# Optimization experiments

Hardware: AMD Instinct MI355X
Metric: run time of the kernel (lower is better)

The kernel has to match this reference:

```python
import jax, jax.numpy as jnp
from jax import lax

D_MODEL = 1024
BATCH = 16
SEQ = 2048
DEPTH = 4

GRID_W = 64
CTX_LEN = 256
N_MIXERS = 3
Q_BLOCK = 128
ROPE_THETA = 10000.0
LN_EPS = 1e-5
RMS_EPS = 1e-6
D_FF = 4 * D_MODEL

MLA_HEADS = 8
MLA_Q_RANK = 512
MLA_KV_RANK = 256
MLA_NOPE = 128
MLA_ROPE = 64
MLA_V = 128

NA_HEADS = 16
NA_HEAD_DIM = D_MODEL // NA_HEADS
NA_WIN_ROWS = 8
NA_WIN_COLS = 16

GQA_HEAD_DIM = 128
GQA_Q_HEADS = D_MODEL // GQA_HEAD_DIM
GQA_KV_HEADS = GQA_Q_HEADS // 4
GQA_GROUP = GQA_Q_HEADS // GQA_KV_HEADS


def _layer_norm(x, g, b):
    xf = x.astype(jnp.float32)
    mu = jnp.mean(xf, -1, keepdims=True)
    var = jnp.mean(jnp.square(xf - mu), -1, keepdims=True)
    return ((xf - mu) * lax.rsqrt(var + LN_EPS) * g + b).astype(x.dtype)


def _rms_norm(x, g):
    xf = x.astype(jnp.float32)
    return (xf * lax.rsqrt(jnp.mean(xf * xf, -1, keepdims=True) + RMS_EPS) * g).astype(x.dtype)


def _rope_1d(x, pos):
    half = x.shape[-1] // 2
    freqs = ROPE_THETA ** (-jnp.arange(half, dtype=jnp.float32) / half)
    ang = pos.astype(jnp.float32)[:, None, None] * freqs
    cos, sin = jnp.cos(ang), jnp.sin(ang)
    xf = x.astype(jnp.float32)
    x1, x2 = xf[..., :half], xf[..., half:]
    return jnp.concatenate([x1 * cos - x2 * sin, x1 * sin + x2 * cos], -1).astype(x.dtype)


def _rope_2d(x, rows, cols):
    h = x.shape[-1] // 2
    return jnp.concatenate([_rope_1d(x[..., :h], rows), _rope_1d(x[..., h:], cols)], -1)


def _grid_positions(s):
    t = jnp.arange(s, dtype=jnp.int32)
    return t // GRID_W, t % GRID_W


def _block_attention(q, k, v, scale):
    b, sq, hk, g, dk = q.shape
    nb = sq // Q_BLOCK
    qb = q.reshape(b, nb, Q_BLOCK, hk, g, dk).transpose(1, 0, 2, 3, 4, 5)

    def step(qi):
        s = jnp.einsum('bqhgd,bkhd->bhgqk', qi, k).astype(jnp.float32) * scale
        p = jax.nn.softmax(s, axis=-1).astype(v.dtype)
        return jnp.einsum('bhgqk,bkhd->bqhgd', p, v)

    o = lax.map(step, qb)
    return o.transpose(1, 0, 2, 3, 4, 5).reshape(b, sq, hk * g * v.shape[-1])


def _mla_q(h, w_dq, q_norm, w_uq, rows, cols):
    b, s, _ = h.shape
    q = (_rms_norm(h @ w_dq, q_norm) @ w_uq).reshape(b, s, MLA_HEADS, MLA_NOPE + MLA_ROPE)
    q_nope, q_pe = q[..., :MLA_NOPE], q[..., MLA_NOPE:]
    if rows is not None:
        q_pe = _rope_2d(q_pe, rows, cols)
    return jnp.concatenate([q_nope, q_pe], -1)


def _mla_kv(h, w_dkv, kv_norm, w_ukv, rows, cols):
    b, s, _ = h.shape
    ckv = h @ w_dkv
    c_kv, k_pe = ckv[..., :MLA_KV_RANK], ckv[..., MLA_KV_RANK:]
    kv = (_rms_norm(c_kv, kv_norm) @ w_ukv).reshape(b, s, MLA_HEADS, MLA_NOPE + MLA_V)
    k_nope, v = kv[..., :MLA_NOPE], kv[..., MLA_NOPE:]
    k_pe = k_pe[:, :, None, :]
    if rows is not None:
        k_pe = _rope_2d(k_pe, rows, cols)
    k = jnp.concatenate([k_nope, jnp.broadcast_to(k_pe, (b, s, MLA_HEADS, MLA_ROPE))], -1)
    return k, v


def _mla_mixer(h, hc, w_dq, q_norm, w_uq, w_dkv, kv_norm, w_ukv, w_o, need_ctx):
    rows, cols = _grid_positions(h.shape[1])
    scale = (MLA_NOPE + MLA_ROPE) ** -0.5
    q = _mla_q(h, w_dq, q_norm, w_uq, rows, cols)
    k, v = _mla_kv(h, w_dkv, kv_norm, w_ukv, rows, cols)
    kc, vc = _mla_kv(hc, w_dkv, kv_norm, w_ukv, None, None)
    k_all = jnp.concatenate([kc, k], 1)
    v_all = jnp.concatenate([vc, v], 1)
    out = _block_attention(q[:, :, :, None], k_all, v_all, scale) @ w_o
    out_c = None
    if need_ctx:
        qc = _mla_q(hc, w_dq, q_norm, w_uq, None, None)
        out_c = _block_attention(qc[:, :, :, None], kc, vc, scale) @ w_o
    return out, out_c


def _na_mixer(h, hc, w_qkv, b_qkv, rpb, w_o, need_ctx):
    b, s, _ = h.shape
    n_rows = s // GRID_W
    kr = min(NA_WIN_ROWS, n_rows)
    scale = NA_HEAD_DIM ** -0.5

    def proj(t):
        qkv = (t @ w_qkv + b_qkv).reshape(t.shape[0], t.shape[1], 3, NA_HEADS, NA_HEAD_DIM)
        return qkv[:, :, 0], qkv[:, :, 1], qkv[:, :, 2]

    q, k, v = proj(h)
    qc, kc, vc = proj(hc)
    grid = (b, n_rows, GRID_W, NA_HEADS, NA_HEAD_DIM)
    q_grid, k_grid, v_grid = q.reshape(grid), k.reshape(grid), v.reshape(grid)

    r_idx = jnp.arange(n_rows, dtype=jnp.int32)
    row_start = jnp.clip(r_idx - kr // 2, 0, n_rows - kr)
    c_idx = jnp.arange(GRID_W, dtype=jnp.int32)
    col_start = jnp.clip(c_idx - NA_WIN_COLS // 2, 0, GRID_W - NA_WIN_COLS)
    col_valid = (c_idx[None, :] >= col_start[:, None]) & (c_idx[None, :] < col_start[:, None] + NA_WIN_COLS)
    mask = jnp.tile(col_valid, (1, kr))
    dc = jnp.clip(c_idx[None, :] - c_idx[:, None] + NA_WIN_COLS - 1, 0, 2 * NA_WIN_COLS - 2)
    rpb_cols = rpb[:, :, dc]

    def row_step(args):
        r, rs = args
        q_row = lax.dynamic_index_in_dim(q_grid, r, axis=1, keepdims=False)
        k_strip = lax.dynamic_slice_in_dim(k_grid, rs, kr, axis=1).reshape(b, kr * GRID_W, NA_HEADS, NA_HEAD_DIM)
        v_strip = lax.dynamic_slice_in_dim(v_grid, rs, kr, axis=1).reshape(b, kr * GRID_W, NA_HEADS, NA_HEAD_DIM)
        dr = rs + jnp.arange(kr, dtype=jnp.int32) - r + NA_WIN_ROWS - 1
        bias = jnp.take(rpb_cols, dr, axis=1).transpose(0, 2, 1, 3).reshape(NA_HEADS, GRID_W, kr * GRID_W)
        s_lat = jnp.einsum('bqhd,bkhd->bhqk', q_row, k_strip).astype(jnp.float32) * scale + bias
        s_lat = jnp.where(mask, s_lat, -jnp.inf)
        s_ctx = jnp.einsum('bqhd,bkhd->bhqk', q_row, kc).astype(jnp.float32) * scale
        p = jax.nn.softmax(jnp.concatenate([s_ctx, s_lat], -1), axis=-1).astype(v.dtype)
        return jnp.einsum('bhqk,bkhd->bqhd', p, jnp.concatenate([vc, v_strip], 1))

    o = lax.map(row_step, (r_idx, row_start))
    out = o.transpose(1, 0, 2, 3, 4).reshape(b, s, NA_HEADS * NA_HEAD_DIM) @ w_o
    out_c = None
    if need_ctx:
        out_c = _block_attention(qc[:, :, :, None], kc, vc, scale) @ w_o
    return out, out_c


def _gqa_proj(t, w_qkv, q_norm, k_norm, rows, cols):
    bb, ss, _ = t.shape
    nq = GQA_Q_HEADS * GQA_HEAD_DIM
    nk = GQA_KV_HEADS * GQA_HEAD_DIM
    qkv = t @ w_qkv
    q = _rms_norm(qkv[..., :nq].reshape(bb, ss, GQA_Q_HEADS, GQA_HEAD_DIM), q_norm)
    k = _rms_norm(qkv[..., nq:nq + nk].reshape(bb, ss, GQA_KV_HEADS, GQA_HEAD_DIM), k_norm)
    v = qkv[..., nq + nk:].reshape(bb, ss, GQA_KV_HEADS, GQA_HEAD_DIM)
    if rows is not None:
        q = _rope_2d(q, rows, cols)
        k = _rope_2d(k, rows, cols)
    return q.reshape(bb, ss, GQA_KV_HEADS, GQA_GROUP, GQA_HEAD_DIM), k, v


def _gqa_mixer(h, hc, w_qkv, q_norm, k_norm, w_o, need_ctx):
    rows, cols = _grid_positions(h.shape[1])
    scale = GQA_HEAD_DIM ** -0.5
    q, k, v = _gqa_proj(h, w_qkv, q_norm, k_norm, rows, cols)
    qc, kc, vc = _gqa_proj(hc, w_qkv, q_norm, k_norm, None, None)
    out = _block_attention(q, jnp.concatenate([kc, k], 1), jnp.concatenate([vc, v], 1), scale) @ w_o
    out_c = None
    if need_ctx:
        out_c = _block_attention(qc, kc, vc, scale) @ w_o
    return out, out_c


def _mlp(h, w1, w2):
    return jnp.square(jax.nn.relu(h @ w1)) @ w2


def setup_inputs(seed: int = 0) -> dict:
    key = jax.random.key(seed)
    ks = iter(jax.random.split(key, 32))
    beta = (8.0 * DEPTH) ** -0.25
    n_a = len(range(0, DEPTH, N_MIXERS))
    n_b = len(range(1, DEPTH, N_MIXERS))
    n_c = len(range(2, DEPTH, N_MIXERS))
    D = D_MODEL

    def nrm(shape, s=1.0):
        return jax.random.normal(next(ks), shape, jnp.float32) * s

    def w(shape, fan_in, g=1.0):
        return nrm(shape, g * fan_in ** -0.5)

    def gain(shape):
        return 1.0 + nrm(shape, 0.05)

    return {
        "x": nrm((BATCH, SEQ, D)),
        "c": nrm((BATCH, D)),
        "ctx": nrm((BATCH, CTX_LEN, D)),
        "c_ctx": nrm((D,)),
        "ada_w": w((DEPTH, D, 6 * D), D),
        "ada_b": nrm((DEPTH, 6 * D), 0.02),
        "ln1_g": gain((DEPTH, D)),
        "ln1_b": nrm((DEPTH, D), 0.02),
        "ln2_g": gain((DEPTH, D)),
        "ln2_b": nrm((DEPTH, D), 0.02),
        "mlp_w1": w((DEPTH, D, D_FF), D),
        "mlp_w2": w((DEPTH, D_FF, D), D_FF, beta),
        "mla_w_dq": w((n_a, D, MLA_Q_RANK), D),
        "mla_q_norm": gain((n_a, MLA_Q_RANK)),
        "mla_w_uq": w((n_a, MLA_Q_RANK, MLA_HEADS * (MLA_NOPE + MLA_ROPE)), MLA_Q_RANK),
        "mla_w_dkv": w((n_a, D, MLA_KV_RANK + MLA_ROPE), D),
        "mla_kv_norm": gain((n_a, MLA_KV_RANK)),
        "mla_w_ukv": w((n_a, MLA_KV_RANK, MLA_HEADS * (MLA_NOPE + MLA_V)), MLA_KV_RANK),
        "mla_w_o": w((n_a, MLA_HEADS * MLA_V, D), MLA_HEADS * MLA_V, beta),
        "na_w_qkv": w((n_b, D, 3 * NA_HEADS * NA_HEAD_DIM), D),
        "na_b_qkv": nrm((n_b, 3 * NA_HEADS * NA_HEAD_DIM), 0.02),
        "na_rpb": nrm((n_b, NA_HEADS, 2 * NA_WIN_ROWS - 1, 2 * NA_WIN_COLS - 1), 0.1),
        "na_w_o": w((n_b, NA_HEADS * NA_HEAD_DIM, D), NA_HEADS * NA_HEAD_DIM, beta),
        "gqa_w_qkv": w((n_c, D, (GQA_Q_HEADS + 2 * GQA_KV_HEADS) * GQA_HEAD_DIM), D),
        "gqa_q_norm": gain((n_c, GQA_HEAD_DIM)),
        "gqa_k_norm": gain((n_c, GQA_HEAD_DIM)),
        "gqa_w_o": w((n_c, GQA_Q_HEADS * GQA_HEAD_DIM, D), GQA_Q_HEADS * GQA_HEAD_DIM, beta),
    }


def reference(x, c, ctx, c_ctx, ada_w, ada_b, ln1_g, ln1_b, ln2_g, ln2_b, mlp_w1, mlp_w2,
              mla_w_dq, mla_q_norm, mla_w_uq, mla_w_dkv, mla_kv_norm, mla_w_ukv, mla_w_o,
              na_w_qkv, na_b_qkv, na_rpb, na_w_o,
              gqa_w_qkv, gqa_q_norm, gqa_k_norm, gqa_w_o):
    alpha = (2.0 * DEPTH) ** 0.25
    for i in range(DEPTH):
        kind, j = i % N_MIXERS, i // N_MIXERS
        need_ctx = i < DEPTH - 1
        mod = (jax.nn.silu(c) @ ada_w[i] + ada_b[i])[:, None, :]
        mod_c = jax.nn.silu(c_ctx) @ ada_w[i] + ada_b[i]
        sh1, sc1, g1, sh2, sc2, g2 = jnp.split(mod, 6, axis=-1)
        csh1, csc1, cg1, csh2, csc2, cg2 = jnp.split(mod_c, 6, axis=-1)

        h = x * (1 + sc1) + sh1
        hc = ctx * (1 + csc1) + csh1
        if kind == 0:
            y, yc = _mla_mixer(h, hc, mla_w_dq[j], mla_q_norm[j], mla_w_uq[j], mla_w_dkv[j],
                               mla_kv_norm[j], mla_w_ukv[j], mla_w_o[j], need_ctx)
        elif kind == 1:
            y, yc = _na_mixer(h, hc, na_w_qkv[j], na_b_qkv[j], na_rpb[j], na_w_o[j], need_ctx)
        else:
            y, yc = _gqa_mixer(h, hc, gqa_w_qkv[j], gqa_q_norm[j], gqa_k_norm[j], gqa_w_o[j], need_ctx)
        x = _layer_norm(alpha * x + g1 * y, ln1_g[i], ln1_b[i])
# ... rest of the reference not shown
```

## Files before the change

### kernel.hip

```cpp
#include <hip/hip_runtime.h>
#include <hip/hip_cooperative_groups.h>
#include <cstdio>
#include <cstdint>
namespace cg = cooperative_groups;
namespace pg8 {
#define PG8_LAS __attribute__((address_space(3)))
typedef unsigned short bf16_t;
typedef short bf16x8 __attribute__((ext_vector_type(8)));
typedef float f32x4 __attribute__((ext_vector_type(4)));
typedef unsigned u32x4 __attribute__((ext_vector_type(4)));
constexpr int BM = 256, BK = 64, HALF = 128, HTB = HALF * BK * 2  , STAGE_BYTES = 8 * HTB, NXCD = 8, WGM = 8;

__host__ __device__ __forceinline__ int lds_byte(int r, int c) { const int st = (r >> 4) * 2 + (c >> 5), rr = r & 15, cc = c & 31, ob = rr * 64 + cc * 2; return st * 1024 + (ob ^ (((ob >> 9) & 1) << 5)); }
__host__ __device__ __forceinline__ void stage_rc(int b, int& R, int& C) { const int st = b / 1024, sb = b % 1024, swz = sb ^ (((sb >> 9) & 1) << 5); R = (st >> 1) * 16 + swz / 64; C = (st & 1) * 32 + (swz % 64) / 2; }
__host__ __device__ __forceinline__ int perm32(int rho) { const int n = rho >> 4, i = rho & 15; return 8 * (i >> 2) + 4 * n + (i & 3); }

struct Unit { int pm, pn; };
struct Gemm { const bf16_t* A; int lda; const bf16_t* Bt; int M, N, K; };

struct StaticOrder {
    int nM, nN, nwg, G, c;
    __host__ __device__ void init(int M, int N, int G_, int c_) { nM = M / BM; nN = N / BM; nwg = nM * nN; G = G_; c = c_; }
    __host__ __device__ bool next(int i, Unit& u) const {
        const long L = (long)i * G + c; if (L >= nwg) return false;
// ... 14 lines not shown
    bf16_t* O; int ldc; const float* bias; int act;
    __device__ __forceinline__ void operator()(const f32x4 (&acc)[2][2][4][2], const Unit& u, int wr, int wc, int fr, int fq) const {
        const int row0 = u.pm * BM + wr * 64 + fr; const int col0 = u.pn * BM + wc * 32 + 8 * fq;
        f32x4 bv[2][2];
#pragma unroll
        for (int bj = 0; bj < 2; ++bj)
#pragma unroll
            for (int n = 0; n < 2; ++n) bv[bj][n] = bias ? *(const f32x4*)(bias + col0 + bj * HALF + 4 * n) : (f32x4){0.f, 0.f, 0.f, 0.f};
#pragma unroll
        for (int ai = 0; ai < 2; ++ai)
#pragma unroll
            for (int m = 0; m < 4; ++m) { bf16_t* rowp = O + (size_t)(row0 + ai * HALF + m * 16) * ldc + col0;
#pragma unroll
                for (int bj = 0; bj < 2; ++bj) { f32x4 v0 = acc[ai][bj][m][0] + bv[bj][0], v1 = acc[ai][bj][m][1] + bv[bj][1];
                    if (act) {
#pragma unroll
                        for (int j = 0; j < 4; ++j) { float a = v0[j] > 0.f ? v0[j] : 0.f, b = v1[j] > 0.f ? v1[j] : 0.f; v0[j] = a * a; v1[j] = b * b; } }
                    u32x4 w; w.x = cvt_pk_bf16(v0[0], v0[1]); w.y = cvt_pk_bf16(v0[2], v0[3]); w.z = cvt_pk_bf16(v1[0], v1[1]); w.w = cvt_pk_bf16(v1[2], v1[3]);
                    *(u32x4*)(rowp + bj * HALF) = w; } }
    }
};
struct EpiResid {
    static constexpr bool PERM = false, AFTER_DRAIN = false;
    float* xlat; float* xctx; const float* gate; float alpha;
    __device__ __forceinline__ void operator()(const f32x4 (&acc)[2][2][4][2], const Unit& u, int wr, int wc, int fr, int fq) const {
        const int col0 = u.pn * BM + wc * 32 + 4 * fq;
        const int midx = u.pm < 128 ? (u.pm >> 3) : 16;
        float* xb = u.pm < 128 ? xlat + (size_t)u.pm * BM * 1024 : xctx + (size_t)(u.pm - 128) * BM * 1024;
        const float* gp = gate + (size_t)midx * 6144 + col0;
        f32x4 gv[2][2];
#pragma unroll
        for (int bj = 0; bj < 2; ++bj)
#pragma unroll
            for (int n = 0; n < 2; ++n) gv[bj][n] = *(const f32x4*)(gp + bj * HALF + n * 16);
#pragma unroll
        for (int ai = 0; ai < 2; ++ai)
#pragma unroll
            for (int m = 0; m < 4; ++m) { float* rowp = xb + (size_t)(wr * 64 + fr + ai * HALF + m * 16) * 1024 + col0;
#pragma unroll
                for (int bj = 0; bj < 2; ++bj)
#pragma unroll
                    for (int n = 0; n < 2; ++n) { f32x4* p = (f32x4*)(rowp + bj * HALF + n * 16); const f32x4 x = *p; *p = x * alpha + gv[bj][n] * acc[ai][bj][m][n]; } }
    }
};
template <class Epi, class Sched, bool ALIGN_EPI = false, bool SP2 = false>
__device__ __forceinline__ void gemm_phase(PG8_LAS unsigned char* lds, const Gemm g, const Sched& S, const Epi& E) {
    int tid_o = threadIdx.x; asm volatile("" : "+v"(tid_o));
    const int tid = tid_o, wid = __builtin_amdgcn_readfirstlane(tid >> 6), lane = tid & 63, wr = wid >> 2, wc = wid & 3, fr = lane & 15, fq = lane >> 4;
    const int K = g.K, nt = K / BK;
    unsigned voffA[2], voffB[2];
#pragma unroll
    for (int i = 0; i < 2; ++i) { int R, C; stage_rc(tid * 16 + i * 8192, R, C); const int Rb = Epi::PERM ? ((R & ~31) + perm32(R & 31)) : R;
        voffA[i] = (unsigned)(R * g.lda + C) * 2u; voffB[i] = (unsigned)(Rb * K + C) * 2u; }
    const size_t kstep = (size_t)(BK * 2);
    const size_t hstep = (size_t)HALF * K * 2, hstepA = (size_t)HALF * g.lda * 2;
    const size_t tstep = 2 * hstep, tstepA = 2 * hstepA;
    const unsigned ldsw = (unsigned)wid * 1024u;
    const int aoff = lds_byte(wr * 64 + fr, fq * 8), boff = lds_byte(wc * 32 + fr, fq * 8);
#define PG8_SA(b, h) (((b) * 2 + (h)) * HTB)
#define PG8_SB(b, h) ((4 + (b) * 2 + (h)) * HTB)
#define PG8_STAGE(bufoff, gbase, voff) do { _Pragma("unroll") for (int _i = 0; _i < 2; ++_i) \
        __builtin_amdgcn_global_load_lds((const unsigned*)((const char*)(gbase) + (voff)[_i]), (PG8_LAS unsigned*)(lds + (bufoff) + ldsw + _i * 8192), 16, 0, 0); } while (0)
#define PG8_LDA(dst, b, h) do { _Pragma("unroll") for (int m = 0; m < 4; ++m) _Pragma("unroll") for (int k = 0; k < 2; ++k) dst[m][k] = *(const PG8_LAS bf16x8*)(lds + PG8_SA(b, h) + aoff + m * 2048 + k * 1024); } while (0)
#define PG8_LDB(dst, b, h) do { _Pragma("unroll") for (int n = 0; n < 2; ++n) _Pragma("unroll") for (int k = 0; k < 2; ++k) dst[n][k] = *(const PG8_LAS bf16x8*)(lds + PG8_SB(b, h) + boff + n * 2048 + k * 1024); } while (0)
#define PG8_MMA(ai, bj, At, Bt) do { __builtin_amdgcn_s_setprio(1); _Pragma("unroll") for (int m = 0; m < 4; ++m) _Pragma("unroll") for (int n = 0; n < 2; ++n) _Pragma("unroll") for (int k = 0; k < 2; ++k) \
// ... 100 lines not shown
#define LAS __attribute__((address_space(3)))
typedef unsigned short bf16;
typedef short bf16x8 __attribute__((ext_vector_type(8)));
typedef short s16x4 __attribute__((ext_vector_type(4)));
typedef float f32x4 __attribute__((ext_vector_type(4)));
typedef float f32x16 __attribute__((ext_vector_type(16)));
typedef unsigned u32x4 __attribute__((ext_vector_type(4)));
typedef unsigned u32x2 __attribute__((ext_vector_type(2)));

constexpr int DM = 1024, NB = 16, SEQ = 2048, CTX = 256, DFF = 4096;
constexpr int MLAT = NB * SEQ, MCTX = NB * CTX, MTOT = MLAT + MCTX;
constexpr int NWAVES = 8, NTHR = 512;
constexpr float LN_EPS = 1e-5f, RMS_EPS = 1e-6f, LOG2E = 1.4426950408889634f, L2THETA = 13.287712379549449f;
constexpr size_t MiB = 1u << 20, MEL = 1u << 20;
constexpr size_t W_MLP = 0;
constexpr size_t W_MLA = 32 * MEL;
constexpr size_t W_MLA_STRIDE = 3 * MEL + MEL / 4;
constexpr size_t W_NA = W_MLA + 2 * W_MLA_STRIDE;
constexpr size_t W_GQA = W_NA + 4 * MEL;
constexpr size_t W_END = W_GQA + 2 * MEL + MEL / 2;
constexpr size_t WS_MOD = 90 * MiB, WS_XCTX = 92 * MiB, WS_HA = 108 * MiB, WS_SCR = 180 * MiB, WS_END = 504 * MiB;
static_assert(W_END * 2 == 90 * MiB, "weights");
constexpr int LDS_BYTES = 147456;

__device__ __forceinline__ float bf2f(unsigned short b) { return __uint_as_float((unsigned)b << 16); }
__device__ __forceinline__ unsigned pk2(float lo, float hi) { return pg8::cvt_pk_bf16(lo, hi); }
__device__ __forceinline__ float wave_sum(float v) {
#pragma unroll
    for (int o = 1; o < 64; o <<= 1) v += __shfl_xor(v, o);
    return v;
}

__device__ __forceinline__ void transpose_item(const float* W, int N, bf16* WT, int ldt, int row_off, LAS float* scr, int item, int lane) {
    const int nblk = N / 32, kb = item / nblk, nb = item % nblk, k0 = 64 * kb, n0 = 32 * nb;
#pragma unroll 8
    for (int i = 0; i < 32; ++i) { const int kk = 2 * i + (lane >> 5); scr[kk * 33 + (lane & 31)] = W[(size_t)(k0 + kk) * N + n0 + (lane & 31)]; }
    asm volatile("s_waitcnt lgkmcnt(0)" ::: "memory");
    const int c = lane & 7;
#pragma unroll
    for (int j = 0; j < 4; ++j) { const int n = (lane >> 3) + 8 * j; const LAS float* s = scr + (8 * c) * 33 + n;
        u32x4 o; o.x = pk2(s[0 * 33], s[1 * 33]); o.y = pk2(s[2 * 33], s[3 * 33]); o.z = pk2(s[4 * 33], s[5 * 33]); o.w = pk2(s[6 * 33], s[7 * 33]);
        *(u32x4*)(WT + (size_t)(row_off + n0 + n) * ldt + k0 + 8 * c) = o; }
    asm volatile("s_waitcnt lgkmcnt(0)" ::: "memory");
}

struct Args { const float* in[27]; float* out; unsigned char* ws; };
// ... 36 lines not shown
    __syncthreads();
    LAS float* scr = (LAS float*)(lds + wid * 16384);
    const int gw = blockIdx.x * NWAVES + wid, NGW = G * NWAVES;
    for (int mi = 0; mi < 22; ++mi) {
        const float* src; int K, N, ldt, roff; bf16* dst;
        if (mi < 8) { const int l = mi >> 1; if (mi & 1) { src = a.in[11] + (size_t)l * 4 * MEL; K = 4096; N = 1024; dst = Wb + W_MLP + (size_t)l * 8 * MEL + 4 * MEL; } else { src = a.in[10] + (size_t)l * 4 * MEL; K = 1024; N = 4096; dst = Wb + W_MLP + (size_t)l * 8 * MEL; } ldt = K; roff = 0; }
        else if (mi < 18) { const int j = (mi - 8) / 5, w = (mi - 8) % 5; bf16* base = Wb + W_MLA + j * W_MLA_STRIDE;
            if (w == 0) { src = a.in[12] + (size_t)j * 1024 * 512; K = 1024; N = 512; dst = base; ldt = 1024; roff = 0; }
            else if (w == 1) { src = a.in[15] + (size_t)j * 1024 * 320; K = 1024; N = 320; dst = base; ldt = 1024; roff = 512; }
            else if (w == 2) { src = a.in[14] + (size_t)j * 512 * 1536; K = 512; N = 1536; dst = base + MEL; ldt = 512; roff = 0; }
            else if (w == 3) { src = a.in[17] + (size_t)j * 256 * 2048; K = 256; N = 2048; dst = base + MEL + 3 * MEL / 4; ldt = 256; roff = 0; }
            else { src = a.in[18] + (size_t)j * MEL; K = 1024; N = 1024; dst = base + 2 * MEL + MEL / 4; ldt = 1024; roff = 0; } }
        else if (mi == 18) { src = a.in[19]; K = 1024; N = 3072; dst = Wb + W_NA; ldt = 1024; roff = 0; }
        else if (mi == 19) { src = a.in[22]; K = 1024; N = 1024; dst = Wb + W_NA + 3 * MEL; ldt = 1024; roff = 0; }
        else if (mi == 20) { src = a.in[23]; K = 1024; N = 1536; dst = Wb + W_GQA; ldt = 1024; roff = 0; }
        else { src = a.in[26]; K = 1024; N = 1024; dst = Wb + W_GQA + MEL + MEL / 2; ldt = 1024; roff = 0; }
        const int nitems = (K / 64) * (N / 32);
        for (int it = gw; it < nitems; it += NGW) transpose_item(src, N, dst, ldt, roff, scr, it, lane);
    }
    for (int j = 0; j < 2; ++j) { u32x4* z = (u32x4*)(Wb + W_MLA + j * W_MLA_STRIDE + (size_t)832 * 1024); const int n16 = 192 * 1024 * 2 / 16;
        for (int i = blockIdx.x * NTHR + tid; i < n16; i += G * NTHR) z[i] = (u32x4){0u, 0u, 0u, 0u}; }
}

__device__ __forceinline__ void rowpass(const float* slat, const float* sctx, float* xlat, float* xctx, bool do_ln, const float* lg, const float* lb,
                                        const float* modl, int sc_off, int sh_off, bool write_ha, bf16* HA, int nrows, int lane, int wid, int G) {
    const int gw = blockIdx.x * NWAVES + wid, NGW = G * NWAVES;
    for (int row = gw; row < nrows; row += NGW) {
        const bool lat = row < MLAT;
        const float* sp = lat ? slat + (size_t)row * DM : sctx + (size_t)(row - MLAT) * DM;
        float* xp = lat ? xlat + (size_t)row * DM : xctx + (size_t)(row - MLAT) * DM;
        f32x4 v[4];
#pragma unroll
        for (int j = 0; j < 4; ++j) v[j] = *(const f32x4*)(sp + (64 * j + lane) * 4);
        if (do_ln) {
            float s = 0.f;
#pragma unroll
            for (int j = 0; j < 4; ++j) s += (v[j][0] + v[j][1]) + (v[j][2] + v[j][3]);
            const float mean = wave_sum(s) * (1.f / DM); float s2 = 0.f;
#pragma unroll
            for (int j = 0; j < 4; ++j) { v[j] = v[j] - mean; s2 += (v[j][0] * v[j][0] + v[j][1] * v[j][1]) + (v[j][2] * v[j][2] + v[j][3] * v[j][3]); }
            const float rstd = 1.f / sqrtf(wave_sum(s2) * (1.f / DM) + LN_EPS);
#pragma unroll
            for (int j = 0; j < 4; ++j) { const f32x4 g = *(const f32x4*)(lg + (64 * j + lane) * 4), b = *(const f32x4*)(lb + (64 * j + lane) * 4); v[j] = v[j] * rstd * g + b; }
        }
#pragma unroll
        for (int j = 0; j < 4; ++j) *(f32x4*)(xp + (64 * j + lane) * 4) = v[j];
        if (write_ha) {
            const float* mp = modl + (size_t)(lat ? (row >> 11) : 16) * 6144;
#pragma unroll
            for (int j = 0; j < 4; ++j) { const f32x4 sc = *(const f32x4*)(mp + sc_off + (64 * j + lane) * 4), sh = *(const f32x4*)(mp + sh_off + (64 * j + lane) * 4);
                const f32x4 h = v[j] * (sc + 1.f) + sh; u32x2 w; w.x = pk2(h[0], h[1]); w.y = pk2(h[2], h[3]);
                *(u32x2*)(HA + (size_t)row * DM + (64 * j + lane) * 4) = w; }
        }
    }
}

__device__ __forceinline__ void mla_rownorm(bf16* CQ, const float* qn, const float* kvn, int lane, int wid, int G) {
    const int gw = blockIdx.x * NWAVES + wid, NGW = G * NWAVES;
    for (int row = gw; row < MTOT; row += NGW) {
        bf16* rp = CQ + (size_t)row * 1024;
        const u32x4 qa = *(const u32x4*)(rp + lane * 8); const u32x2 ka = *(const u32x2*)(rp + 512 + lane * 4); const float pe = bf2f(rp[768 + lane]);
        float q[8], k[4];
#pragma unroll
        for (int i = 0; i < 4; ++i) { q[2 * i] = __uint_as_float(qa[i] << 16); q[2 * i + 1] = __uint_as_float(qa[i] & 0xffff0000u); }
#pragma unroll
        for (int i = 0; i < 2; ++i) { k[2 * i] = __uint_as_float(ka[i] << 16); k[2 * i + 1] = __uint_as_float(ka[i] & 0xffff0000u); }
        float sq = 0.f, sk = 0.f;
#pragma unroll
        for (int i = 0; i < 8; ++i) sq += q[i] * q[i];
#pragma unroll
        for (int i = 0; i < 4; ++i) sk += k[i] * k[i];
        const float rq = 1.f / sqrtf(wave_sum(sq) * (1.f / 512.f) + RMS_EPS), rk = 1.f / sqrtf(wave_sum(sk) * (1.f / 256.f) + RMS_EPS);
        const f32x4 g0 = *(const f32x4*)(qn + lane * 8), g1 = *(const f32x4*)(qn + lane * 8 + 4), gk = *(const f32x4*)(kvn + lane * 4);
        u32x4 qo; qo.x = pk2(q[0] * rq * g0[0], q[1] * rq * g0[1]); qo.y = pk2(q[2] * rq * g0[2], q[3] * rq * g0[3]); qo.z = pk2(q[4] * rq * g1[0], q[5] * rq * g1[1]); qo.w = pk2(q[6] * rq * g1[2], q[7] * rq * g1[3]);
        u32x2 ko; ko.x = pk2(k[0] * rk * gk[0], k[1] * rk * gk[1]); ko.y = pk2(k[2] * rk * gk[2], k[3] * rk * gk[3]);
        *(u32x4*)(rp + lane * 8) = qo; *(u32x2*)(rp + 512 + lane * 4) = ko;
        const float other = __shfl_xor(pe, 16);
        if (row < MLAT) {
            const int s = row & (SEQ - 1); const float pos = (float)((lane < 32) ? (s >> 6) : (s & 63));
            const float ang = pos * __builtin_amdgcn_exp2f(-(float)(lane & 15) * (L2THETA / 16.f));
            const float cs = __cosf(ang), sn = __sinf(ang);
            const float o = ((lane >> 4) & 1) ? (other * sn + pe * cs) : (pe * cs - other * sn);
            rp[768 + lane] = (bf16)(pk2(o, 0.f) & 0xffffu);
        }
    }
}

__device__ __forceinline__ void gqa_qkpass(bf16* QKV, const float* qn, const float* kn, int lane, int wid, int G) {
    const int gw = blockIdx.x * NWAVES + wid, NGW = G * NWAVES;
    const int d1 = lane < 32 ? lane : lane + 32, d2 = d1 + 32;
    const float gq1 = qn[d1], gq2 = qn[d2], gk1 = kn[d1], gk2 = kn[d2];
    const float fr = __builtin_amdgcn_exp2f(-(float)(lane & 31) * (L2THETA / 32.f));
    for (int it = gw; it < MTOT * 10; it += NGW) {
        const int row = it / 10, hh = it - row * 10;
        bf16* kp = QKV + (size_t)row * 1536 + hh * 128;
        const float g1 = hh < 8 ? gq1 : gk1, g2 = hh < 8 ? gq2 : gk2;
        const float x1 = bf2f(kp[d1]), x2 = bf2f(kp[d2]);
        const float rstd = 1.f / sqrtf(wave_sum(x1 * x1 + x2 * x2) * (1.f / 128.f) + RMS_EPS);
        float y1 = x1 * rstd * g1, y2 = x2 * rstd * g2;
        if (row < MLAT) {
            const int s = row & (SEQ - 1); const float pos = (float)((lane < 32) ? (s >> 6) : (s & 63));
            const float ang = pos * fr; const float cs = __cosf(ang), sn = __sinf(ang);
            const float o1 = y1 * cs - y2 * sn, o2 = y1 * sn + y2 * cs; y1 = o1; y2 = o2;
        }
        kp[d1] = (bf16)(pk2(y1, 0.f) & 0xffffu); kp[d2] = (bf16)(pk2(y2, 0.f) & 0xffffu);
    }
}
__device__ __forceinline__ void mla_qrope(bf16* Qb, int lane, int wid, int G) {
    const int gw = blockIdx.x * NWAVES + wid, NGW = G * NWAVES;
    const int hd = lane >> 3, half = (lane >> 2) & 1, i0 = 4 * (lane & 3);
    float fr[4];
#pragma unroll
    for (int i = 0; i < 4; ++i) fr[i] = __builtin_amdgcn_exp2f(-(float)(i0 + i) * (L2THETA / 16.f));
    for (int row = gw; row < MLAT; row += NGW) {
        bf16* p = Qb + (size_t)row * 1536 + hd * 192 + 128 + 32 * half + i0;
        const u32x2 a = *(const u32x2*)p, b = *(const u32x2*)(p + 16);
        const int s = row & (SEQ - 1); const float pos = (float)(half == 0 ? (s >> 6) : (s & 63));
        float x1[4], x2[4], o1[4], o2[4];
        x1[0] = __uint_as_float(a.x << 16); x1[1] = __uint_as_float(a.x & 0xffff0000u); x1[2] = __uint_as_float(a.y << 16); x1[3] = __uint_as_float(a.y & 0xffff0000u);
        x2[0] = __uint_as_float(b.x << 16); x2[1] = __uint_as_float(b.x & 0xffff0000u); x2[2] = __uint_as_float(b.y << 16); x2[3] = __uint_as_float(b.y & 0xffff0000u);
#pragma unroll
        for (int i = 0; i < 4; ++i) { const float ang = pos * fr[i]; const float cs = __cosf(ang), sn = __sinf(ang); o1[i] = x1[i] * cs - x2[i] * sn; o2[i] = x1[i] * sn + x2[i] * cs; }
        u32x2 wa, wb; wa.x = pk2(o1[0], o1[1]); wa.y = pk2(o1[2], o1[3]); wb.x = pk2(o2[0], o2[1]); wb.y = pk2(o2[2], o2[3]);
        *(u32x2*)p = wa; *(u32x2*)(p + 16) = wb;
    }
}

struct AttnP { const bf16* Q; int ldq; const bf16* K; int ldk; const bf16* K2; int ldk2; const bf16* V; int ldv; bf16* O; const float* gq; const float* rpb; };
// ... 120 lines not shown
#undef ATT_TROW
    l_run += __shfl_xor(l_run, 32);
    const float inv = 1.f / l_run;
    bf16* op = P.O + qg * DM + ooff + 4 * hi;
#pragma unroll
    for (int d = 0; d < NDB; ++d)
#pragma unroll
        for (int g = 0; g < 4; ++g) { u32x2 w; w.x = pk2(o[d][4 * g] * inv, o[d][4 * g + 1] * inv); w.y = pk2(o[d][4 * g + 2] * inv, o[d][4 * g + 3] * inv);
            *(u32x2*)(op + d * 32 + g * 8) = w; }
    __syncthreads();
}

template <int MODE>
__device__ __forceinline__ void attn_phase(const AttnP& P, bool need_ctx, LAS unsigned char* lds, int tid, int lane, int wid, int G) {
    constexpr int NH = MODE == 1 ? 16 : 8;
    const int bx = blockIdx.x; const int vcu = (G % 8 == 0) ? (bx % 8) * (G / 8) + bx / 8 : bx;
    const int nlat = NB * NH * 8, nctx = need_ctx ? NB * NH : 0;
    for (int u = vcu; u < nlat + nctx; u += G) {
        if (u < nlat) { const int qb = u & 7, bh = u >> 3; attn_unit<MODE>(P, bh / NH, bh % NH, qb, false, lds, tid, lane, wid); }
        else { const int bh = u - nlat; attn_unit<MODE>(P, bh / NH, bh % NH, 0, true, lds, tid, lane, wid); }
    }
}

__global__ void __launch_bounds__(NTHR, 2) mega_fwd(Args a) {
    extern __shared__ __attribute__((aligned(16))) unsigned char lds_raw[];
    LAS unsigned char* lds = (LAS unsigned char*)lds_raw;
    cg::grid_group grid = cg::this_grid();
    const int tid = threadIdx.x, lane = tid & 63, wid = __builtin_amdgcn_readfirstlane(tid >> 6), G = gridDim.x;
    unsigned char* ws = a.ws;
    bf16* Wb = (bf16*)ws; float* mod = (float*)(ws + WS_MOD); float* xctx = (float*)(ws + WS_XCTX); float* xlat = a.out;
    bf16* HA = (bf16*)(ws + WS_HA); bf16* SCR = (bf16*)(ws + WS_SCR);
    const float alpha = 1.681792830507429f;

#ifndef T_NOPRO
    prologue(a, lds, tid, lane, wid, G);
#endif
    grid.sync();
    rowpass(a.in[0], a.in[2], xlat, xctx, false, nullptr, nullptr, mod, 1024, 0, true, HA, MTOT, lane, wid, G);
    grid.sync();

    for (int layer = 0; layer < 4; ++layer) {
        const int kind = layer % 3, j = layer / 3;
        const bool need_ctx = layer < 3;
        const int Mx = need_ctx ? MTOT : MLAT;
        const float* modl = mod + (size_t)layer * 17 * 6144;
        const int head = kind == 0 ? 6 : (kind == 1 ? 2 : 3);
        for (int op = 0; op < head + 5; ++op) {
            int tid = threadIdx.x; asm volatile("" : "+v"(tid)); const int lane = tid & 63;
            int type = 0; bool sync_after = true;
            pg8::Gemm g{nullptr, 0, nullptr, 0, 0, 0}; pg8::EpiBf16 eb{nullptr, 0, nullptr, 0}; int goff = 0; int lnsub = 0;
            if (op < head) {
                if (kind == 0) {
                    bf16* base = Wb + W_MLA + j * W_MLA_STRIDE; bf16* CQ = SCR; bf16* Qb = SCR + (size_t)MTOT * 1024; bf16* KV = Qb + (size_t)MTOT * 1536;
                    if (op == 0) { g = pg8::Gemm{HA, 1024, base, MTOT, 1024, 1024}; eb = pg8::EpiBf16{CQ, 1024, nullptr, 0}; }
                    else if (op == 1) type = 3;
                    else if (op == 2) { g = pg8::Gemm{CQ, 1024, base + MEL, Mx, 1536, 512}; eb = pg8::EpiBf16{Qb, 1536, nullptr, 0}; sync_after = false; }
                    else if (op == 3) { g = pg8::Gemm{CQ + 512, 1024, base + MEL + 3 * MEL / 4, MTOT, 2048, 256}; eb = pg8::EpiBf16{KV, 2048, nullptr, 0}; }
                    else if (op == 4) type = 6;
                    else type = 2;
                } else if (kind == 1) {
                    if (op == 0) { g = pg8::Gemm{HA, 1024, Wb + W_NA, MTOT, 3072, 1024}; eb = pg8::EpiBf16{SCR, 3072, a.in[20], 0}; }
                    else type = 2;
                } else {
                    if (op == 0) { g = pg8::Gemm{HA, 1024, Wb + W_GQA, MTOT, 1536, 1024}; eb = pg8::EpiBf16{SCR, 1536, nullptr, 0}; }
                    else if (op == 1) type = 4;
                    else type = 2;
                }
            } else {
                const int to = op - head;
                if (to == 0) { type = 1; const bf16* wo = kind == 0 ? Wb + W_MLA + j * W_MLA_STRIDE + 2 * MEL + MEL / 4 : (kind == 1 ? Wb + W_NA + 3 * MEL : Wb + W_GQA + MEL + MEL / 2);
                    g = pg8::Gemm{HA, 1024, wo, Mx, 1024, 1024}; goff = 2048; }
                else if (to == 1) { type = 5; lnsub = 0; }
                else if (to == 2) { g = pg8::Gemm{HA, 1024, Wb + W_MLP + (size_t)layer * 8 * MEL, Mx, 4096, 1024}; eb = pg8::EpiBf16{SCR, 4096, nullptr, 1}; }
                else if (to == 3) { type = 1; g = pg8::Gemm{SCR, 4096, Wb + W_MLP + (size_t)layer * 8 * MEL + 4 * MEL, Mx, 1024, 4096}; goff = 5120; }
                else { type = 5; lnsub = 1; }
            }
#ifndef T_NOGEMM
            if (type == 0) {
                pg8::StaticOrder S; S.init(g.M, g.N, G, (int)blockIdx.x);
                pg8::gemm_phase<pg8::EpiBf16, pg8::StaticOrder, true, true>(lds, g, S, eb);
            } else if (type == 1) {
                pg8::StaticOrder S; S.init(g.M, g.N, G, (int)blockIdx.x);
                pg8::EpiResid er{xlat, xctx, modl + goff, alpha};
                pg8::gemm_phase<pg8::EpiResid, pg8::StaticOrder, true, true>(lds, g, S, er);
            } else
#endif
            if (type == 2) {
                if (kind == 0) { bf16* CQ = SCR; bf16* Qb = SCR + (size_t)MTOT * 1024; bf16* KV = Qb + (size_t)MTOT * 1536;
                    AttnP P{Qb, 1536, KV, 2048, CQ + 768, 1024, KV, 2048, HA, nullptr, nullptr};
#ifndef T_NOA0
attn_phase<0>(P, need_ctx, lds, tid, lane, wid, G);
#endif
 }
                else if (kind == 1) { AttnP P{SCR, 3072, SCR, 3072, nullptr, 0, SCR, 3072, HA, nullptr, a.in[21]};
#ifndef T_NOA1
attn_phase<1>(P, need_ctx, lds, tid, lane, wid, G);
#endif
 }
                else { AttnP P{SCR, 1536, SCR, 1536, nullptr, 0, SCR, 1536, HA, a.in[24], nullptr};
#ifndef T_NOA2
attn_phase<2>(P, need_ctx, lds, tid, lane, wid, G);
#endif
 }
            } else if (type == 3) {
                mla_rownorm(SCR, a.in[13] + j * 512, a.in[16] + j * 256, lane, wid, G);
            } else if (type == 4) {
                gqa_qkpass(SCR, a.in[24], a.in[25], lane, wid, G);
            } else if (type == 6) {
                mla_qrope(SCR + (size_t)MTOT * 1024, lane, wid, G);
            } else {
                if (lnsub == 0) rowpass(xlat, xctx, xlat, xctx, true, a.in[6] + layer * DM, a.in[7] + layer * DM, modl, 4096, 3072, true, HA, Mx, lane, wid, G);
                else { const bool last = layer == 3; rowpass(xlat, xctx, xlat, xctx, true, a.in[8] + layer * DM, a.in[9] + layer * DM, modl + 17 * 6144, 1024, 0, !last, HA, Mx, lane, wid, G); }
            }
            if (sync_after && !(layer == 3 && op == head + 4)) grid.sync();
        }
    }
}

extern "C" void kernel_launch(void* const* d_in, const int* in_sizes, int n_in, void* d_out, int out_size, void* d_ws, size_t ws_size, hipStream_t stream) {
    static int grid_blocks = 0;
    if (grid_blocks == 0) {
        if (n_in != 27 || out_size != MLAT * DM || ws_size < WS_END) { fprintf(stderr, "kernel_launch: unexpected shapes (n_in %d, out %d, ws %zu)\n", n_in, out_size, ws_size); grid_blocks = -1; return; }
        int dev = 0, cus = 0, per_cu = 0;
        hipGetDevice(&dev);
        hipDeviceGetAttribute(&cus, hipDeviceAttributeMultiprocessorCount, dev);
        hipFuncSetAttribute((const void*)mega_fwd, hipFuncAttributeMaxDynamicSharedMemorySize, LDS_BYTES);
        hipOccupancyMaxActiveBlocksPerMultiprocessor(&per_cu, (const void*)mega_fwd, NTHR, LDS_BYTES);
        if (per_cu < 1) per_cu = 1;
        grid_blocks = cus * per_cu;
    }
    if (grid_blocks < 0) return;
    Args a{};
    for (int i = 0; i < 27; ++i) a.in[i] = (const float*)d_in[i];
    a.out = (float*)d_out; a.ws = (unsigned char*)d_ws;
    void* args[] = {&a};
    hipError_t e = hipLaunchCooperativeKernel((const void*)mega_fwd, dim3(grid_blocks), dim3(NTHR), args, LDS_BYTES, stream);
    if (e != hipSuccess) fprintf(stderr, "cooperative launch failed: %s (grid %d)\n", hipGetErrorString(e), grid_blocks);
}
```

Before: 7.503 ms.

## Replace grid.sync with hierarchical XCD barrier and vectorize row passes

Swaps the cooperative grid.sync between phases for a custom two-level barrier: blocks arrive at a per-XCD counter first, and one leader per XCD then syncs at a global counter. Its control words live in workspace and are zeroed with a memset before each launch. Separately, gqa_qkpass is rewritten to process 8 bf16 elements per lane with vector loads and quad shuffles, and rowpass now handles two rows per wave. The first residual epilogue reads the input x directly so the initial copy of x into the output is skipped. The custom barrier adds a spin timeout path and relies on relaxed atomics plus fences, which risks correctness and hangs. Several debug probe macros are added but are off by default.

```diff
diff --git a/kernel.hip b/kernel.hip
--- a/kernel.hip
+++ b/kernel.hip
@@ -60,11 +60,12 @@
 };
 struct EpiResid {
     static constexpr bool PERM = false, AFTER_DRAIN = false;
-    float* xlat; float* xctx; const float* gate; float alpha;
+    const float* slat; const float* sctx; float* xlat; float* xctx; const float* gate; float alpha;
     __device__ __forceinline__ void operator()(const f32x4 (&acc)[2][2][4][2], const Unit& u, int wr, int wc, int fr, int fq) const {
         const int col0 = u.pn * BM + wc * 32 + 4 * fq;
         const int midx = u.pm < 128 ? (u.pm >> 3) : 16;
         float* xb = u.pm < 128 ? xlat + (size_t)u.pm * BM * 1024 : xctx + (size_t)(u.pm - 128) * BM * 1024;
+        const float* sb = u.pm < 128 ? slat + (size_t)u.pm * BM * 1024 : sctx + (size_t)(u.pm - 128) * BM * 1024;
         const float* gp = gate + (size_t)midx * 6144 + col0;
         f32x4 gv[2][2];
 #pragma unroll
@@ -74,11 +75,11 @@
 #pragma unroll
         for (int ai = 0; ai < 2; ++ai)
 #pragma unroll
-            for (int m = 0; m < 4; ++m) { float* rowp = xb + (size_t)(wr * 64 + fr + ai * HALF + m * 16) * 1024 + col0;
+            for (int m = 0; m < 4; ++m) { const size_t ro = (size_t)(wr * 64 + fr + ai * HALF + m * 16) * 1024 + col0; float* rowp = xb + ro; const float* srow = sb + ro;
 #pragma unroll
                 for (int bj = 0; bj < 2; ++bj)
 #pragma unroll
-                    for (int n = 0; n < 2; ++n) { f32x4* p = (f32x4*)(rowp + bj * HALF + n * 16); const f32x4 x = *p; *p = x * alpha + gv[bj][n] * acc[ai][bj][m][n]; } }
+                    for (int n = 0; n < 2; ++n) { f32x4* p = (f32x4*)(rowp + bj * HALF + n * 16); const f32x4 x = *(const f32x4*)(srow + bj * HALF + n * 16); *p = x * alpha + gv[bj][n] * acc[ai][bj][m][n]; } }
     }
 };
 template <class Epi, class Sched, bool ALIGN_EPI = false, bool SP2 = false>
@@ -225,6 +226,8 @@
 constexpr size_t WS_MOD = 90 * MiB, WS_XCTX = 92 * MiB, WS_HA = 108 * MiB, WS_SCR = 180 * MiB, WS_END = 504 * MiB;
 static_assert(W_END * 2 == 90 * MiB, "weights");
 constexpr int LDS_BYTES = 147456;
+constexpr size_t WS_CTL = 91 * MiB + 768 * 1024, CTL_BYTES = 16384;
+constexpr int LDS_MISC = 131072 + 64;
 
 __device__ __forceinline__ float bf2f(unsigned short b) { return __uint_as_float((unsigned)b << 16); }
 __device__ __forceinline__ unsigned pk2(float lo, float hi) { return pg8::cvt_pk_bf16(lo, hi); }
@@ -307,35 +310,41 @@
         for (int i = blockIdx.x * NTHR + tid; i < n16; i += G * NTHR) z[i] = (u32x4){0u, 0u, 0u, 0u}; }
 }
 
-__device__ __forceinline__ void rowpass(const float* slat, const float* sctx, float* xlat, float* xctx, bool do_ln, const float* lg, const float* lb,
+__device__ __forceinline__ void rowpass(const float* slat, const float* sctx, float* xlat, float* xctx, bool do_ln, bool write_x, const float* lg, const float* lb,
                                         const float* modl, int sc_off, int sh_off, bool write_ha, bf16* HA, int nrows, int lane, int wid, int G) {
     const int gw = blockIdx.x * NWAVES + wid, NGW = G * NWAVES;
-    for (int row = gw; row < nrows; row += NGW) {
-        const bool lat = row < MLAT;
-        const float* sp = lat ? slat + (size_t)row * DM : sctx + (size_t)(row - MLAT) * DM;
-        float* xp = lat ? xlat + (size_t)row * DM : xctx + (size_t)(row - MLAT) * DM;
-        f32x4 v[4];
-#pragma unroll
-        for (int j = 0; j < 4; ++j) v[j] = *(const f32x4*)(sp + (64 * j + lane) * 4);
-        if (do_ln) {
-            float s = 0.f;
-#pragma unroll
-            for (int j = 0; j < 4; ++j) s += (v[j][0] + v[j][1]) + (v[j][2] + v[j][3]);
-            const float mean = wave_sum(s) * (1.f / DM); float s2 = 0.f;
-#pragma unroll
-            for (int j = 0; j < 4; ++j) { v[j] = v[j] - mean; s2 += (v[j][0] * v[j][0] + v[j][1] * v[j][1]) + (v[j][2] * v[j][2] + v[j][3] * v[j][3]); }
-            const float rstd = 1.f / sqrtf(wave_sum(s2) * (1.f / DM) + LN_EPS);
-#pragma unroll
-            for (int j = 0; j < 4; ++j) { const f32x4 g = *(const f32x4*)(lg + (64 * j + lane) * 4), b = *(const f32x4*)(lb + (64 * j + lane) * 4); v[j] = v[j] * rstd * g + b; }
-        }
-#pragma unroll
-        for (int j = 0; j < 4; ++j) *(f32x4*)(xp + (64 * j + lane) * 4) = v[j];
-        if (write_ha) {
-            const float* mp = modl + (size_t)(lat ? (row >> 11) : 16) * 6144;
-#pragma unroll
-            for (int j = 0; j < 4; ++j) { const f32x4 sc = *(const f32x4*)(mp + sc_off + (64 * j + lane) * 4), sh = *(const f32x4*)(mp + sh_off + (64 * j + lane) * 4);
-                const f32x4 h = v[j] * (sc + 1.f) + sh; u32x2 w; w.x = pk2(h[0], h[1]); w.y = pk2(h[2], h[3]);
-                *(u32x2*)(HA + (size_t)row * DM + (64 * j + lane) * 4) = w; }
+    for (int row0 = gw * 2; row0 < nrows; row0 += NGW * 2) {
+        f32x4 v[2][4];
+#pragma unroll
+        for (int r = 0; r < 2; ++r) { const int row = row0 + r; const float* sp = row < MLAT ? slat + (size_t)row * DM : sctx + (size_t)(row - MLAT) * DM;
+#pragma unroll
+            for (int j = 0; j < 4; ++j) v[r][j] = *(const f32x4*)(sp + (64 * j + lane) * 4); }
+#pragma unroll
+        for (int r = 0; r < 2; ++r) {
+            const int row = row0 + r; const bool lat = row < MLAT;
+            float* xp = lat ? xlat + (size_t)row * DM : xctx + (size_t)(row - MLAT) * DM;
+            if (do_ln) {
+                float s = 0.f;
+#pragma unroll
+                for (int j = 0; j < 4; ++j) s += (v[r][j][0] + v[r][j][1]) + (v[r][j][2] + v[r][j][3]);
+                const float mean = wave_sum(s) * (1.f / DM); float s2 = 0.f;
+#pragma unroll
+                for (int j = 0; j < 4; ++j) { v[r][j] = v[r][j] - mean; s2 += (v[r][j][0] * v[r][j][0] + v[r][j][1] * v[r][j][1]) + (v[r][j][2] * v[r][j][2] + v[r][j][3] * v[r][j][3]); }
+                const float rstd = 1.f / sqrtf(wave_sum(s2) * (1.f / DM) + LN_EPS);
+#pragma unroll
+                for (int j = 0; j < 4; ++j) { const f32x4 g = *(const f32x4*)(lg + (64 * j + lane) * 4), b = *(const f32x4*)(lb + (64 * j + lane) * 4); v[r][j] = v[r][j] * rstd * g + b; }
+            }
+            if (write_x) {
+#pragma unroll
+                for (int j = 0; j < 4; ++j) *(f32x4*)(xp + (64 * j + lane) * 4) = v[r][j];
+            }
+            if (write_ha) {
+                const float* mp = modl + (size_t)(lat ? (row >> 11) : 16) * 6144;
+#pragma unroll
+                for (int j = 0; j < 4; ++j) { const f32x4 sc = *(const f32x4*)(mp + sc_off + (64 * j + lane) * 4), sh = *(const f32x4*)(mp + sh_off + (64 * j + lane) * 4);
+                    const f32x4 h = v[r][j] * (sc + 1.f) + sh; u32x2 w; w.x = pk2(h[0], h[1]); w.y = pk2(h[2], h[3]);
+                    *(u32x2*)(HA + (size_t)row * DM + (64 * j + lane) * 4) = w; }
+            }
         }
     }
 }
@@ -373,22 +382,38 @@
 
 __device__ __forceinline__ void gqa_qkpass(bf16* QKV, const float* qn, const float* kn, int lane, int wid, int G) {
     const int gw = blockIdx.x * NWAVES + wid, NGW = G * NWAVES;
-    const int d1 = lane < 32 ? lane : lane + 32, d2 = d1 + 32;
-    const float gq1 = qn[d1], gq2 = qn[d2], gk1 = kn[d1], gk2 = kn[d2];
-    const float fr = __builtin_amdgcn_exp2f(-(float)(lane & 31) * (L2THETA / 32.f));
-    for (int it = gw; it < MTOT * 10; it += NGW) {
-        const int row = it / 10, hh = it - row * 10;
-        bf16* kp = QKV + (size_t)row * 1536 + hh * 128;
-        const float g1 = hh < 8 ? gq1 : gk1, g2 = hh < 8 ? gq2 : gk2;
-        const float x1 = bf2f(kp[d1]), x2 = bf2f(kp[d2]);
-        const float rstd = 1.f / sqrtf(wave_sum(x1 * x1 + x2 * x2) * (1.f / 128.f) + RMS_EPS);
-        float y1 = x1 * rstd * g1, y2 = x2 * rstd * g2;
+    const int j = lane & 15, sub = lane >> 4;
+    const bool second = (j & 4) != 0, colhalf = j >= 8;
+    const f32x4 gq0 = *(const f32x4*)(qn + 8 * j), gq1 = *(const f32x4*)(qn + 8 * j + 4), gk0 = *(const f32x4*)(kn + 8 * j), gk1 = *(const f32x4*)(kn + 8 * j + 4);
+    float fr[8];
+#pragma unroll
+    for (int e = 0; e < 8; ++e) fr[e] = __builtin_amdgcn_exp2f(-(float)(8 * (j & 3) + e) * (L2THETA / 32.f));
+    for (int it = gw; it < MTOT * 3; it += NGW) {
+        const int row = it / 3, hh = (it - row * 3) * 4 + sub;
+        const bool act = hh < 10;
+        bf16* p = QKV + (size_t)row * 1536 + (act ? hh : 0) * 128 + 8 * j;
+        const u32x4 raw = *(const u32x4*)p;
+        float x[8];
+#pragma unroll
+        for (int i = 0; i < 4; ++i) { x[2 * i] = __uint_as_float(raw[i] << 16); x[2 * i + 1] = __uint_as_float(raw[i] & 0xffff0000u); }
+        float ss = 0.f;
+#pragma unroll
+        for (int e = 0; e < 8; ++e) ss += x[e] * x[e];
+        ss += __shfl_xor(ss, 1); ss += __shfl_xor(ss, 2); ss += __shfl_xor(ss, 4); ss += __shfl_xor(ss, 8);
+        const float rstd = 1.f / sqrtf(ss * (1.f / 128.f) + RMS_EPS);
+        const bool isq = hh < 8;
+#pragma unroll
+        for (int e = 0; e < 8; ++e) { const float g = e < 4 ? (isq ? gq0[e & 3] : gk0[e & 3]) : (isq ? gq1[e & 3] : gk1[e & 3]); x[e] *= rstd * g; }
+        float y[8];
+#pragma unroll
+        for (int e = 0; e < 8; ++e) y[e] = __shfl_xor(x[e], 4);
         if (row < MLAT) {
-            const int s = row & (SEQ - 1); const float pos = (float)((lane < 32) ? (s >> 6) : (s & 63));
-            const float ang = pos * fr; const float cs = __cosf(ang), sn = __sinf(ang);
-            const float o1 = y1 * cs - y2 * sn, o2 = y1 * sn + y2 * cs; y1 = o1; y2 = o2;
+            const int s = row & (SEQ - 1); const float pos = (float)(colhalf ? (s & 63) : (s >> 6));
+#pragma unroll
+            for (int e = 0; e < 8; ++e) { const float ang = pos * fr[e]; const float cs = __cosf(ang), sn = __sinf(ang);
+                x[e] = second ? (y[e] * sn + x[e] * cs) : (x[e] * cs - y[e] * sn); }
         }
-        kp[d1] = (bf16)(pk2(y1, 0.f) & 0xffffu); kp[d2] = (bf16)(pk2(y2, 0.f) & 0xffffu);
+        if (act) { u32x4 w; w.x = pk2(x[0], x[1]); w.y = pk2(x[2], x[3]); w.z = pk2(x[4], x[5]); w.w = pk2(x[6], x[7]); *(u32x4*)p = w; }
     }
 }
 __device__ __forceinline__ void mla_qrope(bf16* Qb, int lane, int wid, int G) {
@@ -555,6 +580,75 @@
     }
 }
 
+
+#define XB_TMO      128
+#define XB_XCNT(j)  (256  + 64 * (j))
+#define XB_XSUB(j)  (1280 + 64 * (j))
+#define XB_XGEN(j)  (2304 + 64 * (j))
+#define XB_TOP      3328
+#define XB_TOPGEN   3392
+#define XCD_BAR_WORDS 3456
+#define XB_SPIN_CAP (1u << 18)
+
+__device__ __forceinline__ unsigned xb_ld(unsigned* p)              { return __hip_atomic_load(p, __ATOMIC_RELAXED, __HIP_MEMORY_SCOPE_AGENT); }
+__device__ __forceinline__ unsigned xb_add(unsigned* p, unsigned v) { return __hip_atomic_fetch_add(p, v, __ATOMIC_RELAXED, __HIP_MEMORY_SCOPE_AGENT); }
+__device__ __forceinline__ unsigned xb_xcc_id() { return (unsigned)__builtin_amdgcn_s_getreg((3 << 11) | 20) & 0xFu; }
+#define XB_SPIN(cond, bar) do { unsigned _sp = 0; while (cond) { __builtin_amdgcn_s_sleep(1); \
+    if ((++_sp & 255u) == 0u) { if (xb_ld(&(bar)[XB_TMO])) break; if (_sp > XB_SPIN_CAP) { atomicAdd(&(bar)[XB_TMO], 1u); break; } } } } while (0)
+
+struct XcdBarrier {
+    unsigned* bar; unsigned x;
+    volatile LAS unsigned* st;
+};
+
+__device__ __forceinline__ XcdBarrier xcd_barrier_post(unsigned* bar, volatile LAS unsigned* st) {
+    XcdBarrier b; b.bar = bar; b.x = xb_xcc_id(); b.st = st;
+    if (threadIdx.x == 0) (void)xb_add(&bar[XB_XCNT(b.x)], 1u);
+    return b;
+}
+__device__ __forceinline__ void xcd_barrier_complete(unsigned* bar, unsigned x, unsigned& nloc, unsigned& nx) {
+    const unsigned G = gridDim.x * gridDim.y * gridDim.z;
+    unsigned sum, cnt, mine, sp = 0u;
+    for (;;) {
+        sum = 0u; cnt = 0u; mine = 0u;
+#pragma unroll
+        for (unsigned j = 0; j < 16; ++j) { const unsigned c = xb_ld(&bar[XB_XCNT(j)]); sum += c; cnt += (c > 0u) ? 1u : 0u; mine = (j == x) ? c : mine; }
+        if (sum == G) break;
+        __builtin_amdgcn_s_sleep(1);
+        if ((++sp & 255u) == 0u) { if (xb_ld(&bar[XB_TMO])) break; if (sp > XB_SPIN_CAP) { atomicAdd(&bar[XB_TMO], 1u); break; } }
+    }
+    nloc = mine > 0u ? mine : 1u; nx = cnt > 0u ? cnt : 1u;
+}
+
+__device__ __forceinline__ void xcd_barrier(const XcdBarrier& b) {
+    asm volatile("s_waitcnt vmcnt(0)" ::: "memory");
+    __syncthreads();
+    if (threadIdx.x == 0) {
+        unsigned* bar = b.bar;
+        __builtin_amdgcn_s_waitcnt(0);
+        unsigned nloc = b.st[0], nx = b.st[1];
+        if (nloc == 0u) { xcd_barrier_complete(bar, b.x, nloc, nx); b.st[0] = nloc; b.st[1] = nx; }
+        const unsigned old = xb_add(&bar[XB_XSUB(b.x)], 1u);
+        const unsigned gen = old / nloc;
+        if (old + 1u == (gen + 1u) * nloc) {
+            __builtin_amdgcn_fence(__ATOMIC_RELEASE, "agent");
+            asm volatile("s_waitcnt vmcnt(0)" ::: "memory");
+            const unsigned og = xb_add(&bar[XB_TOP], 1u);
+            const unsigned tg = og / nx;
+            if (og + 1u == (tg + 1u) * nx) xb_add(&bar[XB_TOPGEN], 1u);
+            else XB_SPIN(xb_ld(&bar[XB_TOPGEN]) == tg, bar);
+            __builtin_amdgcn_fence(__ATOMIC_ACQUIRE, "agent");
+            xb_add(&bar[XB_XGEN(b.x)], 1u);
+            asm volatile("s_waitcnt vmcnt(0)" ::: "memory");
+        } else {
+            XB_SPIN(xb_ld(&bar[XB_XGEN(b.x)]) == gen, bar);
+            __builtin_amdgcn_fence(__ATOMIC_ACQUIRE, "agent");
+            asm volatile("s_waitcnt vmcnt(0)" ::: "memory");
+        }
+    }
+    __syncthreads();
+}
+
 __global__ void __launch_bounds__(NTHR, 2) mega_fwd(Args a) {
     extern __shared__ __attribute__((aligned(16))) unsigned char lds_raw[];
     LAS unsigned char* lds = (LAS unsigned char*)lds_raw;
@@ -564,13 +658,21 @@
     bf16* Wb = (bf16*)ws; float* mod = (float*)(ws + WS_MOD); float* xctx = (float*)(ws + WS_XCTX); float* xlat = a.out;
     bf16* HA = (bf16*)(ws + WS_HA); bf16* SCR = (bf16*)(ws + WS_SCR);
     const float alpha = 1.681792830507429f;
+    volatile LAS unsigned* bst = (volatile LAS unsigned*)(lds + LDS_MISC);
+    if (threadIdx.x < 2) bst[threadIdx.x] = 0u;
+    __syncthreads();
+    XcdBarrier bar = xcd_barrier_post((unsigned*)(ws + WS_CTL), bst);
 
 #ifndef T_NOPRO
     prologue(a, lds, tid, lane, wid, G);
 #endif
+#ifdef PROBE_PRO2
     grid.sync();
-    rowpass(a.in[0], a.in[2], xlat, xctx, false, nullptr, nullptr, mod, 1024, 0, true, HA, MTOT, lane, wid, G);
+    prologue(a, lds, tid, lane, wid, G);
+#endif
     grid.sync();
+    rowpass(a.in[0], a.in[2], xlat, xctx, false, false, nullptr, nullptr, mod, 1024, 0, true, HA, MTOT, lane, wid, G);
+    xcd_barrier(bar);
 
     for (int layer = 0; layer < 4; ++layer) {
         const int kind = layer % 3, j = layer / 3;
@@ -578,6 +680,9 @@
         const int Mx = need_ctx ? MTOT : MLAT;
         const float* modl = mod + (size_t)layer * 17 * 6144;
         const int head = kind == 0 ? 6 : (kind == 1 ? 2 : 3);
+#ifdef PROBE_REP
+        int probe_done = 0;
+#endif
         for (int op = 0; op < head + 5; ++op) {
             int tid = threadIdx.x; asm volatile("" : "+v"(tid)); const int lane = tid & 63;
             int type = 0; bool sync_after = true;
@@ -613,8 +718,13 @@
                 pg8::StaticOrder S; S.init(g.M, g.N, G, (int)blockIdx.x);
                 pg8::gemm_phase<pg8::EpiBf16, pg8::StaticOrder, true, true>(lds, g, S, eb);
             } else if (type == 1) {
+#ifdef PROBE_T1
+                { pg8::StaticOrder S0; S0.init(g.M, g.N, G, (int)blockIdx.x); pg8::EpiBf16 ed{g.A == HA ? SCR : HA, 1024, nullptr, 0};
+                  pg8::gemm_phase<pg8::EpiBf16, pg8::StaticOrder, true, true>(lds, g, S0, ed); xcd_barrier(bar); }
+#endif
                 pg8::StaticOrder S; S.init(g.M, g.N, G, (int)blockIdx.x);
-                pg8::EpiResid er{xlat, xctx, modl + goff, alpha};
+                const bool first_ = (layer == 0 && goff == 2048);
+                pg8::EpiResid er{first_ ? a.in[0] : xlat, first_ ? a.in[2] : xctx, xlat, xctx, modl + goff, alpha};
                 pg8::gemm_phase<pg8::EpiResid, pg8::StaticOrder, true, true>(lds, g, S, er);
             } else
 #endif
@@ -642,10 +752,17 @@
             } else if (type == 6) {
                 mla_qrope(SCR + (size_t)MTOT * 1024, lane, wid, G);
             } else {
-                if (lnsub == 0) rowpass(xlat, xctx, xlat, xctx, true, a.in[6] + layer * DM, a.in[7] + layer * DM, modl, 4096, 3072, true, HA, Mx, lane, wid, G);
-                else { const bool last = layer == 3; rowpass(xlat, xctx, xlat, xctx, true, a.in[8] + layer * DM, a.in[9] + layer * DM, modl + 17 * 6144, 1024, 0, !last, HA, Mx, lane, wid, G); }
-            }
-            if (sync_after && !(layer == 3 && op == head + 4)) grid.sync();
+                if (lnsub == 0) rowpass(xlat, xctx, xlat, xctx, true, true, a.in[6] + layer * DM, a.in[7] + layer * DM, modl, 4096, 3072, true, HA, Mx, lane, wid, G);
+                else { const bool last = layer == 3; rowpass(xlat, xctx, xlat, xctx, true, true, a.in[8] + layer * DM, a.in[9] + layer * DM, modl + 17 * 6144, 1024, 0, !last, HA, Mx, lane, wid, G); }
+            }
+            if (sync_after && !(layer == 3 && op == head + 4)) { xcd_barrier(bar);
+#ifdef PROBE_SYNC2
+                xcd_barrier(bar);
+#endif
+            }
+#ifdef PROBE_REP
+            if (type == PROBE_REP && !(probe_done & 1)) { probe_done |= 1; --op; } else probe_done = 0;
+#endif
         }
     }
 }
@@ -663,6 +780,7 @@
         grid_blocks = cus * per_cu;
     }
     if (grid_blocks < 0) return;
+    if (hipMemsetAsync((char*)d_ws + WS_CTL, 0, CTL_BYTES, stream) != hipSuccess) { fprintf(stderr, "kernel_launch: memset failed\n"); return; }
     Args a{};
     for (int i = 0; i < 27; ++i) a.in[i] = (const float*)d_in[i];
     a.out = (float*)d_out; a.ws = (unsigned char*)d_ws;
```

Result: faster. 6.700 ms (-10.7%).
